# Kernel tuning notes

Hardware: AMD Instinct MI355X
Metric: run time of the kernel (lower is better)

## Reference

```python
"""Hybrid bidirectional encoder trunk (Hymba-style parallel head groups), DEPTH layers,
applied with the same weights to two request groups.

Each layer: [macaron half-step SwiGLU FFN] -> [parallel mixer: windowed GQA attention with
per-head sink logits || FNet 2-D Fourier mixing over channel groups] -> [macaron half-step SwiGLU FFN].
Every sub-layer: sandwich RMSNorm (pre and post) with adaLN shift/scale/gate from the conditioning c.

Inputs:  x_prompt (BATCH, SEQ, D_MODEL), x_sample (DEC_BATCH, DEC_SEQ, D_MODEL),
         c_prompt (BATCH, D_MODEL), c_sample (DEC_BATCH, D_MODEL), weights stacked over DEPTH.
Outputs: (y_prompt (BATCH, SEQ, D_MODEL), y_sample (DEC_BATCH, DEC_SEQ, D_MODEL)).
"""
import jax, jax.numpy as jnp
from jax import lax

D_MODEL = 2048
BATCH = 1
SEQ = 8192
DEPTH = 2
DEC_BATCH = 4
DEC_SEQ = 8192

MIX_WIDTH = D_MODEL
HEAD_DIM = 128
ATTN_WIDTH = MIX_WIDTH // 2
N_Q_HEADS = ATTN_WIDTH // HEAD_DIM
N_KV_HEADS = 2
Q_PER_KV = N_Q_HEADS // N_KV_HEADS
KV_WIDTH = N_KV_HEADS * HEAD_DIM
FOURIER_WIDTH = MIX_WIDTH - ATTN_WIDTH
N_FOURIER_GROUPS = 8
FOURIER_GROUP_DIM = FOURIER_WIDTH // N_FOURIER_GROUPS
IN_PROJ_WIDTH = ATTN_WIDTH + 2 * KV_WIDTH + FOURIER_WIDTH
WINDOW = 128
BLOCK = 128
ROPE_THETA = 10000.0
D_FF = 5632
N_SUBLAYERS = 3
N_MOD = 3
RMS_EPS = 1e-6
MOD_SCALE = 0.1
NEG_INF = -1e30


def rms_norm(x, g):
    xf = x.astype(jnp.float32)
    y = xf * lax.rsqrt(jnp.mean(xf * xf, axis=-1, keepdims=True) + RMS_EPS)
    return (y * g.astype(jnp.float32)).astype(x.dtype)


def rope_tables(seq_len):
    inv_freq = ROPE_THETA ** (-jnp.arange(0, HEAD_DIM, 2, dtype=jnp.float32) / HEAD_DIM)
    ang = jnp.arange(seq_len, dtype=jnp.float32)[:, None] * inv_freq[None, :]
    return jnp.cos(ang), jnp.sin(ang)


def apply_rope(t, cos, sin):
    tf = t.astype(jnp.float32)
    t1, t2 = tf[..., : HEAD_DIM // 2], tf[..., HEAD_DIM // 2:]
    c = cos[None, :, None, :]
    s = sin[None, :, None, :]
    return jnp.concatenate([t1 * c - t2 * s, t1 * s + t2 * c], axis=-1).astype(t.dtype)


def band_mask(seq_len):
    nb = seq_len // BLOCK
    n = jnp.arange(nb)[:, None, None]
    i = jnp.arange(BLOCK)[None, :, None]
    j = jnp.arange(3 * BLOCK)[None, None, :]
    qpos = n * BLOCK + i
    kpos = (n - 1) * BLOCK + j
    return (jnp.abs(qpos - kpos) <= WINDOW) & (kpos >= 0) & (kpos < seq_len)


def windowed_gqa_attention(q, k, v, sink, cos, sin, mask):
    B, S, _ = q.shape
    nb = S // BLOCK
    q = apply_rope(q.reshape(B, S, N_Q_HEADS, HEAD_DIM), cos, sin)
    k = apply_rope(k.reshape(B, S, N_KV_HEADS, HEAD_DIM), cos, sin)
    v = v.reshape(B, S, N_KV_HEADS, HEAD_DIM)
    qb = q.reshape(B, nb, BLOCK, N_KV_HEADS, Q_PER_KV, HEAD_DIM)

    def band(t):
        tp = jnp.pad(t, ((0, 0), (BLOCK, BLOCK), (0, 0), (0, 0)))
        tp = tp.reshape(B, nb + 2, BLOCK, N_KV_HEADS, HEAD_DIM)
        return jnp.concatenate([tp[:, :-2], tp[:, 1:-1], tp[:, 2:]], axis=2)

    kb, vb = band(k), band(v)
    scores = jnp.einsum('bnqhgd,bnkhd->bnhgqk', qb, kb,
                        preferred_element_type=jnp.float32) * (HEAD_DIM ** -0.5)
    scores = jnp.where(mask[None, :, None, None], scores, NEG_INF)
    sink_l = sink.astype(jnp.float32).reshape(1, 1, N_KV_HEADS, Q_PER_KV, 1, 1)
    m = jnp.maximum(jnp.max(scores, axis=-1, keepdims=True), sink_l)
    p = jnp.exp(scores - m)
    probs = p / (jnp.sum(p, axis=-1, keepdims=True) + jnp.exp(sink_l - m))
    out = jnp.einsum('bnhgqk,bnkhd->bnqhgd', probs.astype(v.dtype), vb)
    return out.reshape(B, S, ATTN_WIDTH)


def fourier_mix(u, w_lin):
    B, S, _ = u.shape
    ug = u.reshape(B, S, N_FOURIER_GROUPS, FOURIER_GROUP_DIM).astype(jnp.float32)
    f = jnp.fft.fft2(ug, axes=(1, 3), norm='ortho').real.astype(u.dtype)
    out = jnp.einsum('bsgc,gce->bsge', f, w_lin)
    return out.reshape(B, S, FOURIER_WIDTH)


def swiglu(h, w_gate, w_up, w_down):
    return (jax.nn.silu(h @ w_gate) * (h @ w_up)) @ w_down


def encoder_trunk(x, c, w_mod, b_mod, pre_g, post_g, ffn_w_gate, ffn_w_up, ffn_w_down,
                  w_in, attn_sink, fourier_w, branch_g, w_out):
    B, S, D = x.shape
    cos, sin = rope_tables(S)
    mask = band_mask(S)
    c_act = jax.nn.silu(c)
    for l in range(DEPTH):
        mod = (c_act @ w_mod[l] + b_mod[l]).reshape(B, N_SUBLAYERS, N_MOD, D)

        def pre(xx, j):
            shift = mod[:, j, 0][:, None, :]
            scale = mod[:, j, 1][:, None, :]
            return rms_norm(xx, pre_g[l, j]) * (1.0 + scale) + shift

        def post(xx, y, j, weight):
            gate = mod[:, j, 2][:, None, :]
            return xx + weight * (1.0 + gate) * rms_norm(y, post_g[l, j])

        h = pre(x, 0)
        x = post(x, swiglu(h, ffn_w_gate[l, 0], ffn_w_up[l, 0], ffn_w_down[l, 0]), 0, 0.5)

        h = pre(x, 1)
        proj = h @ w_in[l]
        q = proj[..., :ATTN_WIDTH]
        k = proj[..., ATTN_WIDTH:ATTN_WIDTH + KV_WIDTH]
        v = proj[..., ATTN_WIDTH + KV_WIDTH:ATTN_WIDTH + 2 * KV_WIDTH]
        u = proj[..., ATTN_WIDTH + 2 * KV_WIDTH:]
        a_out = rms_norm(windowed_gqa_attention(q, k, v, attn_sink[l], cos, sin, mask), branch_g[l, 0])
        f_out = rms_norm(fourier_mix(u, fourier_w[l]), branch_g[l, 1])
        y = jnp.concatenate([a_out, f_out], axis=-1) @ w_out[l]
        x = post(x, y, 1, 1.0)

        h = pre(x, 2)
        x = post(x, swiglu(h, ffn_w_gate[l, 1], ffn_w_up[l, 1], ffn_w_down[l, 1]), 2, 0.5)
    return x


def setup_inputs(seed: int = 0) -> dict:
    key = jax.random.key(seed)
    ks = jax.random.split(key, 18)
    f32 = jnp.float32

    def nrm(k, shape, scale):
        return jax.random.normal(k, shape, f32) * scale

    return {
        "x_prompt": nrm(ks[0], (BATCH, SEQ, D_MODEL), 1.0),
        "x_sample": nrm(ks[1], (DEC_BATCH, DEC_SEQ, D_MODEL), 1.0),
        "c_prompt": nrm(ks[2], (BATCH, D_MODEL), 1.0),
        "c_sample": nrm(ks[3], (DEC_BATCH, D_MODEL), 1.0),
        "w_mod": nrm(ks[4], (DEPTH, D_MODEL, N_SUBLAYERS * N_MOD * D_MODEL), MOD_SCALE * D_MODEL ** -0.5),
        "b_mod": nrm(ks[5], (DEPTH, N_SUBLAYERS * N_MOD * D_MODEL), 0.01),
        "pre_g": 1.0 + nrm(ks[6], (DEPTH, N_SUBLAYERS, D_MODEL), 0.05),
        "post_g": 1.0 + nrm(ks[7], (DEPTH, N_SUBLAYERS, D_MODEL), 0.05),
        "ffn_w_gate": nrm(ks[8], (DEPTH, 2, D_MODEL, D_FF), D_MODEL ** -0.5),
        "ffn_w_up": nrm(ks[9], (DEPTH, 2, D_MODEL, D_FF), D_MODEL ** -0.5),
        "ffn_w_down": nrm(ks[10], (DEPTH, 2, D_FF, D_MODEL), D_FF ** -0.5),
        "w_in": nrm(ks[11], (DEPTH, D_MODEL, IN_PROJ_WIDTH), D_MODEL ** -0.5),
        "attn_sink": nrm(ks[12], (DEPTH, N_Q_HEADS), 0.5),
        "fourier_w": nrm(ks[13], (DEPTH, N_FOURIER_GROUPS, FOURIER_GROUP_DIM, FOURIER_GROUP_DIM), FOURIER_GROUP_DIM ** -0.5),
        "branch_g": 1.0 + nrm(ks[14], (DEPTH, 2, ATTN_WIDTH), 0.05),
        "w_out": nrm(ks[15], (DEPTH, MIX_WIDTH, D_MODEL), MIX_WIDTH ** -0.5),
    }


def reference(x_prompt, x_sample, c_prompt, c_sample, w_mod, b_mod, pre_g, post_g,
              ffn_w_gate, ffn_w_up, ffn_w_down, w_in, attn_sink, fourier_w, branch_g, w_out):
    y_prompt = encoder_trunk(x_prompt, c_prompt, w_mod, b_mod, pre_g, post_g, ffn_w_gate, ffn_w_up,
                             ffn_w_down, w_in, attn_sink, fourier_w, branch_g, w_out)
    y_sample = encoder_trunk(x_sample, c_sample, w_mod, b_mod, pre_g, post_g, ffn_w_gate, ffn_w_up,
                             ffn_w_down, w_in, attn_sink, fourier_w, branch_g, w_out)
    return (y_prompt, y_sample)
```

## Files before the change

### kernel.hip

```cpp
#include <hip/hip_runtime.h>
#include <cstdio>
#include <cstdint>

#define LAS __attribute__((address_space(3)))
#define GAS __attribute__((address_space(1)))
typedef unsigned short bf16;
typedef short bf16x8 __attribute__((ext_vector_type(8)));
typedef float f32x4 __attribute__((ext_vector_type(4)));
typedef float f32x2 __attribute__((ext_vector_type(2)));
typedef unsigned u32x4 __attribute__((ext_vector_type(4)));
typedef int i32x4 __attribute__((ext_vector_type(4)));
typedef unsigned u32x2 __attribute__((ext_vector_type(2)));
typedef GAS unsigned gu32;

constexpr int DM = 2048, SEQ = 8192, NSEQ = 5, M = NSEQ * SEQ, DFF = 5632, DEPTH = 2;
constexpr int NQ = 1024, NKV = 256, NIN = 2560, NMOD = 18432;
constexpr float RMS_EPS = 1e-6f;
constexpr float QSCALE = 0.08838834764831845f * 1.4426950408889634f;
constexpr float LOG2E = 1.4426950408889634f;
constexpr int NWAVES = 8, NTHREADS = 512;

constexpr size_t MiB = 1u << 20;
constexpr size_t WS_CTL = 0, CTL_ZERO_BYTES = 1 * MiB;
constexpr size_t WS_AMAX = 262144;
constexpr size_t WS_COEF = 1 * MiB;
constexpr size_t WS_SA = WS_COEF + 768 * 1024;
constexpr size_t WS_ROPE = 2 * MiB;
constexpr size_t WS_D1 = 6 * MiB;
constexpr size_t WS_D2 = 6 * MiB + 65536;
constexpr size_t WS_WCS = 7 * MiB;
constexpr size_t WS_W = 9 * MiB;
constexpr size_t W_GU = 0;
constexpr size_t W_D = W_GU + (size_t)2 * 11264 * 2048 * 2;
constexpr size_t W_QK = W_D + (size_t)2 * 2048 * 5632 * 2;
constexpr size_t W_V = W_QK + (size_t)2304 * 2048 * 2;
constexpr size_t W_Z = W_V + (size_t)256 * 2048 * 2;
constexpr size_t W_O = W_Z + (size_t)1024 * 2048 * 2;
constexpr size_t W_LAYER = W_O + (size_t)2048 * 2048 * 2;
static_assert(W_LAYER == 154 * MiB, "weights per layer");
constexpr size_t WS_X = WS_W + 2 * W_LAYER;
constexpr size_t WS_Y = WS_X + 160 * MiB;
constexpr size_t WS_BIG = WS_Y + 160 * MiB;
constexpr size_t WS_Q = WS_BIG, WS_KB = WS_BIG + 80 * MiB, WS_VT = WS_BIG + 100 * MiB, WS_Z1 = WS_BIG + 120 * MiB, WS_Y2 = WS_BIG + 280 * MiB, WS_U = WS_Y2;
constexpr size_t WS_END = WS_BIG + 440 * MiB;
static_assert((size_t)M * DFF * 2 == 440 * MiB && (size_t)M * DM * 2 == 160 * MiB, "sizes");

constexpr int RING_BYTES = 131072;
constexpr int LDSCTL_OFF = 147456, MISC_OFF = LDSCTL_OFF + 320, SSQ_OFF = LDSCTL_OFF + 512;
constexpr int LDS_BYTES = 147456 + 2048;

#define LDS_WAIT() asm volatile("s_waitcnt lgkmcnt(0)" ::: "memory")
#define VM_WAIT() asm volatile("s_waitcnt vmcnt(0)" ::: "memory")
__device__ __forceinline__ unsigned f2bf(float f) { unsigned u = __builtin_bit_cast(unsigned, f); return (u + 0x7fffu + ((u >> 16) & 1u)) >> 16; }
__device__ __forceinline__ unsigned pk2(float lo, float hi) { return f2bf(lo) | (f2bf(hi) << 16); }
__device__ __forceinline__ float bflo(unsigned w) { return __builtin_bit_cast(float, w << 16); }
__device__ __forceinline__ float bfhi(unsigned w) { return __builtin_bit_cast(float, w & 0xffff0000u); }
__device__ __forceinline__ unsigned cvt_pk_bf16(float lo, float hi) { unsigned r; asm volatile("v_cvt_pk_bf16_f32 %0, %1, %2" : "=v"(r) : "v"(lo), "v"(hi)); return r; }

__device__ __forceinline__ int lane_fresh() { int l; asm volatile("v_mbcnt_lo_u32_b32 %0, -1, 0\n\tv_mbcnt_hi_u32_b32 %0, -1, %0" : "=v"(l)); return l; }
__device__ __forceinline__ size_t opaque_zero() { size_t z = 0; asm volatile("" : "+s"(z)); return z; }
namespace pg8 {
constexpr int BM = 256, BK = 64, HALF = 128, HTB = HALF * BK * 2, STAGE_BYTES = 8 * HTB, NXCD = 8, WGM = 4;
__host__ __device__ __forceinline__ int lds_byte(int r, int c) { const int st = (r >> 4) * 2 + (c >> 5), rr = r & 15, cc = c & 31, ob = rr * 64 + cc * 2; return st * 1024 + (ob ^ (((ob >> 9) & 1) << 5)); }
__host__ __device__ __forceinline__ void stage_rc(int b, int& R, int& C) { const int st = b / 1024, sb = b % 1024, swz = sb ^ (((sb >> 9) & 1) << 5); R = (st >> 1) * 16 + swz / 64; C = (st & 1) * 32 + (swz % 64) / 2; }
__host__ __device__ __forceinline__ int perm32(int rho) { const int n = rho >> 4, i = rho & 15; return 8 * (i >> 2) + 4 * n + (i & 3); }

struct Unit { int pm, pn; };
struct StaticOrder {
    int nM, nN, nwg, G, c;
    __device__ void init(int Mr, int Nc, int G_, int c_) { nM = Mr / BM; nN = Nc / BM; nwg = nM * nN; G = G_; c = c_; }
    __device__ bool next(int i, Unit& u) const {
        const long L = (long)i * G + c; if (L >= nwg) return false;
        int wgid = (int)L; { const int q = nwg / NXCD, r = nwg % NXCD, xcd = wgid % NXCD, off = wgid / NXCD; wgid = (xcd < r ? xcd * (q + 1) : r * (q + 1) + (xcd - r) * q) + off; }
        const int nig = WGM * nN, gid = wgid / nig, fm = gid * WGM, gsz = (nM - fm) < WGM ? (nM - fm) : WGM;
        u.pm = fm + ((wgid % nig) % gsz); u.pn = (wgid % nig) / gsz; return true;
    }
};

struct XcdColsOrder {
    int G, c;
    __device__ void init(int G_, int c_) { G = G_; c = c_; }
    __device__ bool next(int i, Unit& u) const {
        const long L = (long)i * G + c; if (L >= 7040) return false;
        const int xcd = (int)L & 7, off = (int)L >> 3; int p, t;
        if ((xcd & 1) == 0) { if (off < 480) { p = off / 6; t = off % 6; } else { const int o = off - 480; p = 80 + o / 5; t = o % 5; } }
        else { if (off < 400) { p = off / 5; t = off % 5; } else { const int o = off - 400; p = 80 + o / 6; t = o % 6; } }
        u.pm = p; u.pn = (t < 5) ? xcd + 8 * t : 40 + (xcd >> 1); return true;
    }
};

struct GeoPlain {
    const char* A; const char* B; int K;
    __device__ __forceinline__ int nt() const { return K / BK; }
    __device__ __forceinline__ const char* a_base(const Unit& u) const { return A + (size_t)u.pm * BM * K * 2; }
    __device__ __forceinline__ const char* b_base(const Unit& u) const { return B + (size_t)u.pn * BM * K * 2; }
    __device__ __forceinline__ unsigned a_off(int R, int C) const { return (unsigned)(R * K + C) * 2u; }
    __device__ __forceinline__ unsigned b_off(int R, int C) const { return (unsigned)(R * K + C) * 2u; }
    __device__ __forceinline__ size_t a_hstep() const { return (size_t)HALF * K * 2; }
    __device__ __forceinline__ size_t b_hstep() const { return (size_t)HALF * K * 2; }
    __device__ __forceinline__ size_t a_kstep() const { return BK * 2; }
    __device__ __forceinline__ size_t b_kstep() const { return BK * 2; }
};
struct GeoP1 {
    const char* A; const char* B;
    __device__ __forceinline__ int nt() const { return 2; }
    __device__ __forceinline__ const char* a_base(const Unit& u) const { return A + (size_t)u.pm * 256 * 128 * 2; }
    __device__ __forceinline__ const char* b_base(const Unit& u) const { return B + ((size_t)(u.pn >> 5) * SEQ + 4 * (u.pn & 31)) * 1024 * 2 + (size_t)u.pm * 128 * 2; }
    __device__ __forceinline__ unsigned a_off(int R, int C) const { return (unsigned)(R * 128 + C) * 2u; }
    __device__ __forceinline__ unsigned b_off(int R, int C) const { return (unsigned)((128 * (R & 63) + (R >> 6)) * 1024 + C) * 2u; }
    __device__ __forceinline__ size_t a_hstep() const { return (size_t)HALF * 128 * 2; }
    __device__ __forceinline__ size_t b_hstep() const { return (size_t)2 * 1024 * 2; }
    __device__ __forceinline__ size_t a_kstep() const { return BK * 2; }
    __device__ __forceinline__ size_t b_kstep() const { return BK * 2; }
};
struct GeoP2 {
    const char* A; const char* B;
    __device__ __forceinline__ int nt() const { return 2; }
    __device__ __forceinline__ const char* a_base(const Unit&) const { return A + opaque_zero(); }
    __device__ __forceinline__ const char* b_base(const Unit& u) const { const int ep = u.pn & 63, g = (u.pn >> 6) & 7, b = u.pn >> 9; return B + ((size_t)(g * 256 + 2 * ep) * M + (size_t)b * SEQ) * 2; }
    __device__ __forceinline__ unsigned a_off(int R, int C) const { return (unsigned)(R * 128 + C) * 2u; }
    __device__ __forceinline__ unsigned b_off(int R, int C) const { return (unsigned)(R * 64 + C) * 2u; }
    __device__ __forceinline__ size_t a_hstep() const { return (size_t)HALF * 128 * 2; }
    __device__ __forceinline__ size_t b_hstep() const { return (size_t)M * 2; }
    __device__ __forceinline__ size_t a_kstep() const { return BK * 2; }
    __device__ __forceinline__ size_t b_kstep() const { return (size_t)128 * M * 2; }
};

struct EpiSwiGLU8;
template <class E> struct AccT { using T = f32x4; static constexpr bool I8 = false; };
template <> struct AccT<EpiSwiGLU8> { using T = i32x4; static constexpr bool I8 = true; };
template <class Epi, class Geo, class Ord>
__device__ __forceinline__ void gemm_phase(LAS unsigned char* lds, const int wid_in, const Geo geo, const Ord& S, const Epi& E) {
    int wid = wid_in; asm volatile("" : "+s"(wid));
    const int lane = lane_fresh(), tid = wid * 64 + lane, wr = wid >> 2, wc = wid & 3, fr = lane & 15, fq = lane >> 4;
    const int nt = geo.nt();
    unsigned voffA[2], voffB[2];
#pragma unroll
    for (int i = 0; i < 2; ++i) { int R, C; stage_rc(tid * 16 + i * 8192, R, C); const int Rb = (R & ~31) + perm32(R & 31);
        voffA[i] = geo.a_off(R, C); voffB[i] = geo.b_off(Rb, C); }
    const size_t kstepA = geo.a_kstep(), kstepB = geo.b_kstep(), hstepA = geo.a_hstep(), hstepB = geo.b_hstep();
    const unsigned ldsw = (unsigned)wid * 1024u;
    const int aoff = lds_byte(wr * 64 + fr, fq * 8), boff = lds_byte(wc * 32 + fr, fq * 8);
#define PG8_SA(b, h) (((b) * 2 + (h)) * HTB)
#define PG8_SB(b, h) ((4 + (b) * 2 + (h)) * HTB)
#define PG8_STAGE(bufoff, gbase, voff) do { _Pragma("unroll") for (int _i = 0; _i < 2; ++_i) \
        __builtin_amdgcn_global_load_lds((const unsigned*)((const char*)(gbase) + (voff)[_i]), (LAS unsigned*)(lds + (bufoff) + ldsw + _i * 8192), 16, 0, 0); } while (0)
#define PG8_LDA(dst, b, h) do { _Pragma("unroll") for (int m = 0; m < 4; ++m) _Pragma("unroll") for (int k = 0; k < 2; ++k) dst[m][k] = *(const LAS bf16x8*)(lds + PG8_SA(b, h) + aoff + m * 2048 + k * 1024); } while (0)
#define PG8_LDB(dst, b, h) do { _Pragma("unroll") for (int n = 0; n < 2; ++n) _Pragma("unroll") for (int k = 0; k < 2; ++k) dst[n][k] = *(const LAS bf16x8*)(lds + PG8_SB(b, h) + boff + n * 2048 + k * 1024); } while (0)
#define PG8_MMA(ai, bj, At, Bt) do { if constexpr ((ai) == 1 && Epi::SKIP_AI1) break; __builtin_amdgcn_s_setprio(1); _Pragma("unroll") for (int m = 0; m < 4; ++m) _Pragma("unroll") for (int n = 0; n < 2; ++n) _Pragma("unroll") for (int k = 0; k < 2; ++k) \
        { if constexpr (AccT<Epi>::I8) acc[ai][bj][m][n] = __builtin_amdgcn_mfma_i32_16x16x64_i8(__builtin_bit_cast(i32x4, Bt[n][k]), __builtin_bit_cast(i32x4, At[m][k]), acc[ai][bj][m][n], 0, 0, 0); \
          else acc[ai][bj][m][n] = __builtin_amdgcn_mfma_f32_16x16x32_bf16(Bt[n][k], At[m][k], acc[ai][bj][m][n], 0, 0, 0); } __builtin_amdgcn_s_setprio(0); } while (0)
#define PG8_WAIT_V(n) asm volatile("s_waitcnt vmcnt(" #n ")" ::: "memory")
#define PG8_WAIT_L(n) asm volatile("s_waitcnt lgkmcnt(" #n ")" ::: "memory")
#define PG8_BAR __builtin_amdgcn_s_barrier()
#define PG8_SCHED __builtin_amdgcn_sched_barrier(0)
    Unit cur, nxt; int ui = 0;
    if (!S.next(0, cur)) return;
    typedef typename AccT<Epi>::T acc_t;
    acc_t acc[2][2][4][2];
#pragma unroll
    for (int a = 0; a < 2; ++a)
#pragma unroll
        for (int b = 0; b < 2; ++b)
// ... 79 lines not shown
#pragma unroll
            for (int m = 0; m < 4; ++m) { bf16* rowp = O + (size_t)(row0 + ai * HALF + m * 16) * DFF + col0;
                const f32x4 g0 = acc[ai][0][m][0], g1 = acc[ai][0][m][1], u0 = acc[ai][1][m][0], u1 = acc[ai][1][m][1];
                u32x4 w; w.x = cvt_pk_bf16(silu_mul(g0[0], u0[0]), silu_mul(g0[1], u0[1])); w.y = cvt_pk_bf16(silu_mul(g0[2], u0[2]), silu_mul(g0[3], u0[3]));
                w.z = cvt_pk_bf16(silu_mul(g1[0], u1[0]), silu_mul(g1[1], u1[1])); w.w = cvt_pk_bf16(silu_mul(g1[2], u1[2]), silu_mul(g1[3], u1[3]));
                *(u32x4*)rowp = w; }
    }
};
struct EpiSwiGLU8 {
    static constexpr bool SKIP_AI1 = false;
    bf16* O; const float* SA; const unsigned* AM;
    __device__ __forceinline__ void operator()(const i32x4 (&acc)[2][2][4][2], const Unit& u, int wr, int wc, int fr, int fq) const {
        const int row0 = u.pm * BM + wr * 64 + fr, col0 = u.pn * HALF + wc * 32 + 8 * fq, cw = u.pn * BM + wc * 32 + 8 * fq;
        f32x4 sg[2], su[2]; float sa[2][4];
#pragma unroll
        for (int n = 0; n < 2; ++n) { sg[n] = __builtin_bit_cast(f32x4, *(const u32x4*)(AM + cw + 4 * n)); su[n] = __builtin_bit_cast(f32x4, *(const u32x4*)(AM + cw + HALF + 4 * n)); }
#pragma unroll
        for (int ai = 0; ai < 2; ++ai)
#pragma unroll
            for (int m = 0; m < 4; ++m) sa[ai][m] = SA[row0 + ai * HALF + m * 16];
#pragma unroll
        for (int n = 0; n < 2; ++n) { sg[n] *= (1.0f / 127.0f); su[n] *= (1.0f / 127.0f); }
#pragma unroll
        for (int ai = 0; ai < 2; ++ai)
#pragma unroll
            for (int m = 0; m < 4; ++m) { bf16* rowp = O + (size_t)(row0 + ai * HALF + m * 16) * DFF + col0; const float s = sa[ai][m];
                const f32x4 g0 = __builtin_convertvector(acc[ai][0][m][0], f32x4) * (sg[0] * s), g1 = __builtin_convertvector(acc[ai][0][m][1], f32x4) * (sg[1] * s);
                const f32x4 u0 = __builtin_convertvector(acc[ai][1][m][0], f32x4) * (su[0] * s), u1 = __builtin_convertvector(acc[ai][1][m][1], f32x4) * (su[1] * s);
                u32x4 w; w.x = cvt_pk_bf16(silu_mul(g0[0], u0[0]), silu_mul(g0[1], u0[1])); w.y = cvt_pk_bf16(silu_mul(g0[2], u0[2]), silu_mul(g0[3], u0[3]));
                w.z = cvt_pk_bf16(silu_mul(g1[0], u1[0]), silu_mul(g1[1], u1[1])); w.w = cvt_pk_bf16(silu_mul(g1[2], u1[2]), silu_mul(g1[3], u1[3]));
                *(u32x4*)rowp = w; }
    }
};
struct EpiRope {
    static constexpr bool SKIP_AI1 = false;
    static constexpr bool HOOK = false;
    bf16* Q; bf16* KB; const float* COS; const float* SIN; bf16* U;
    __device__ __forceinline__ void operator()(const f32x4 (&acc)[2][2][4][2], const Unit& u, int wr, int wc, int fr, int fq) const {
        if (u.pn >= 5) {
            const int row0u = u.pm * BM + wr * 64 + fr, col0 = (u.pn - 5) * BM + wc * 32 + 8 * fq;
#pragma unroll
            for (int ai = 0; ai < 2; ++ai)
#pragma unroll
                for (int m = 0; m < 4; ++m) { bf16* rowp = U + (size_t)(row0u + ai * HALF + m * 16) * 1024 + col0;
#pragma unroll
                    for (int bj = 0; bj < 2; ++bj) { const f32x4 v0 = acc[ai][bj][m][0], v1 = acc[ai][bj][m][1];
                        u32x4 w; w.x = cvt_pk_bf16(v0[0], v0[1]); w.y = cvt_pk_bf16(v0[2], v0[3]); w.z = cvt_pk_bf16(v1[0], v1[1]); w.w = cvt_pk_bf16(v1[2], v1[3]);
                        *(u32x4*)(rowp + bj * HALF) = w; } }
            return;
        }
        const int row0 = u.pm * BM + wr * 64 + fr, hsel = wc >> 1, d0 = 32 * (wc & 1) + 8 * fq;
        const bool isq = u.pn < 4; const float sc = isq ? QSCALE : 1.0f;
        bf16* base = isq ? Q + (2 * u.pn + hsel) * 128 + d0 : KB + hsel * 128 + d0; const size_t ld = isq ? NQ : NKV;
#pragma unroll
        for (int ai = 0; ai < 2; ++ai) {
            f32x4 c0[4], c1[4], s0[4], s1[4];
#pragma unroll
            for (int m = 0; m < 4; ++m) { const int pos = (row0 + ai * HALF + m * 16) & (SEQ - 1);
                c0[m] = *(const f32x4*)(COS + pos * 64 + d0); c1[m] = *(const f32x4*)(COS + pos * 64 + d0 + 4); s0[m] = *(const f32x4*)(SIN + pos * 64 + d0); s1[m] = *(const f32x4*)(SIN + pos * 64 + d0 + 4); }
            u32x4 w1[4], w2[4];
#pragma unroll
            for (int m = 0; m < 4; ++m) {
                const f32x4 a0 = acc[ai][0][m][0], a1 = acc[ai][0][m][1], b0 = acc[ai][1][m][0], b1 = acc[ai][1][m][1];
                const f32x4 o10 = (a0 * c0[m] - b0 * s0[m]) * sc, o11 = (a1 * c1[m] - b1 * s1[m]) * sc, o20 = (a0 * s0[m] + b0 * c0[m]) * sc, o21 = (a1 * s1[m] + b1 * c1[m]) * sc;
                w1[m].x = cvt_pk_bf16(o10[0], o10[1]); w1[m].y = cvt_pk_bf16(o10[2], o10[3]); w1[m].z = cvt_pk_bf16(o11[0], o11[1]); w1[m].w = cvt_pk_bf16(o11[2], o11[3]);
                w2[m].x = cvt_pk_bf16(o20[0], o20[1]); w2[m].y = cvt_pk_bf16(o20[2], o20[3]); w2[m].z = cvt_pk_bf16(o21[0], o21[1]); w2[m].w = cvt_pk_bf16(o21[2], o21[3]); }
// ... 94 lines not shown
            asm volatile("s_waitcnt vmcnt(0)" ::: "memory");
        } else {
            XB_SPIN(xb_ld(&bar[XB_XGEN(b.x)]) == gen, bar);
            __builtin_amdgcn_fence(__ATOMIC_ACQUIRE, "agent");
            asm volatile("s_waitcnt vmcnt(0)" ::: "memory");
        }
    }
    __syncthreads();
}

struct Args { const float* in[16]; float* out; unsigned char* ws; };
struct Frame {
    LAS unsigned char* lds; int tid, lane, wave, G, bid;
    const float *x_prompt, *x_sample, *c_prompt, *c_sample, *w_mod, *b_mod, *pre_g, *post_g, *w_gate, *w_up, *w_down, *w_in, *sink, *four_w, *branch_g, *w_out;
    bf16* XB; bf16* HB; float* OUT; unsigned char* ws;
};
__device__ __forceinline__ float shfl_xor_l(float v, int mask, int lane) { return __builtin_bit_cast(float, __builtin_amdgcn_ds_bpermute((lane ^ mask) << 2, __builtin_bit_cast(int, v))); }
__device__ __forceinline__ float wave_sum(float v, int lane) {
#pragma unroll
    for (int o = 1; o < 64; o <<= 1) v += shfl_xor_l(v, o, lane);
    return v;
}

__device__ __forceinline__ float wave_max(float v, int lane) {
#pragma unroll
    for (int o = 1; o < 64; o <<= 1) v = fmaxf(v, shfl_xor_l(v, o, lane));
    return v;
}
__device__ __forceinline__ unsigned q8_pack(float a, float b, float c, float d, float inv) {
    const unsigned ua = __float_as_uint(fmaf(a, inv, 12582912.0f)), ub = __float_as_uint(fmaf(b, inv, 12582912.0f)), uc = __float_as_uint(fmaf(c, inv, 12582912.0f)), ud = __float_as_uint(fmaf(d, inv, 12582912.0f));
    return __builtin_amdgcn_perm(__builtin_amdgcn_perm(ud, uc, 0x0c0c0400u), __builtin_amdgcn_perm(ub, ua, 0x0c0c0400u), 0x05040100u);
}

__device__ __forceinline__ void transpose_item(const float* W, size_t ldw, int K, bf16* WT, int dest_row0, int k0, int n0, LAS float* scr, int lane) {
#pragma unroll 8
    for (int i = 0; i < 32; ++i) { const int kk = 2 * i + (lane >> 5); scr[kk * 33 + (lane & 31)] = W[(size_t)(k0 + kk) * ldw + n0 + (lane & 31)]; }
    LDS_WAIT(); asm volatile("" ::: "memory");
    const int c = lane & 7;
#pragma unroll
    for (int j = 0; j < 4; ++j) { const int n = (lane >> 3) + 8 * j; const LAS float* s = scr + (8 * c) * 33 + n;
        u32x4 o; o.x = pk2(s[0 * 33], s[1 * 33]); o.y = pk2(s[2 * 33], s[3 * 33]); o.z = pk2(s[4 * 33], s[5 * 33]); o.w = pk2(s[6 * 33], s[7 * 33]);
        *(GAS u32x4*)(WT + (size_t)(dest_row0 + n) * K + k0 + 8 * c) = o; }
    LDS_WAIT(); asm volatile("" ::: "memory");
}
__device__ __forceinline__ void quant_item(const float* W, const unsigned* AM, unsigned char* W8T, int dest_row0, int k0, int n0, LAS float* scr, int lane) {
#pragma unroll 8
    for (int i = 0; i < 32; ++i) { const int kk = 2 * i + (lane >> 5); scr[kk * 33 + (lane & 31)] = W[(size_t)(k0 + kk) * DFF + n0 + (lane & 31)]; }
    const int n = lane >> 1, hf = lane & 1;
    const float am = __uint_as_float(AM[dest_row0 + n]), inv = am > 0.f ? 127.0f / am : 0.f;
    LDS_WAIT(); asm volatile("" ::: "memory");
    const LAS float* t = scr + (32 * hf) * 33 + n;
    u32x4 o0, o1;
    o0.x = q8_pack(t[0 * 33], t[1 * 33], t[2 * 33], t[3 * 33], inv);     o0.y = q8_pack(t[4 * 33], t[5 * 33], t[6 * 33], t[7 * 33], inv);
    o0.z = q8_pack(t[8 * 33], t[9 * 33], t[10 * 33], t[11 * 33], inv);   o0.w = q8_pack(t[12 * 33], t[13 * 33], t[14 * 33], t[15 * 33], inv);
    o1.x = q8_pack(t[16 * 33], t[17 * 33], t[18 * 33], t[19 * 33], inv); o1.y = q8_pack(t[20 * 33], t[21 * 33], t[22 * 33], t[23 * 33], inv);
    o1.z = q8_pack(t[24 * 33], t[25 * 33], t[26 * 33], t[27 * 33], inv); o1.w = q8_pack(t[28 * 33], t[29 * 33], t[30 * 33], t[31 * 33], inv);
    GAS unsigned char* dst = (GAS unsigned char*)(W8T + (size_t)(dest_row0 + n) * DM + k0 + 32 * hf);
    *(GAS u32x4*)dst = o0; *(GAS u32x4*)(dst + 16) = o1;
    LDS_WAIT(); asm volatile("" ::: "memory");
}
__device__ __forceinline__ bf16* wptr(Frame& F, int l, size_t off) { return (bf16*)(F.ws + WS_W + (size_t)l * W_LAYER + off); }

__device__ __forceinline__ void p0a(Frame& F) {
    {
        LAS float* sc = (LAS float*)F.lds;
        LAS float* red = (LAS float*)(F.lds + 40960);
        bool have_c = false;
        for (int it = F.bid; it < 144; it += F.G) {
            if (!have_c) {
                for (int i = F.tid; i < 5 * 2048; i += NTHREADS) { const int b = i >> 11, k = i & 2047; const float c = (b == 0) ? F.c_prompt[k] : F.c_sample[(b - 1) * 2048 + k]; sc[i] = c / (1.0f + __expf(-c)); }
// ... 42 lines not shown
                const int n = chunk * 256 + F.tid;
                atomicMax(AM + (size_t)lf * 11264 + 256 * (n >> 7) + (up ? 128 : 0) + (n & 127), __float_as_uint(v)); }
            __syncthreads();
        }
    }
    const int gt = F.bid * NTHREADS + F.tid, NGT = F.G * NTHREADS;
    for (int i = gt; i < SEQ * 64; i += NGT) { const int pos = i >> 6, k = i & 63; const float inv = (float)pow(10000.0, -(double)(2 * k) / 128.0); const float ang = (float)pos * inv;
        double sd, cd; sincos((double)ang, &sd, &cd); ((float*)(F.ws + WS_ROPE))[i] = (float)cd; ((float*)(F.ws + WS_ROPE + 2 * MiB))[i] = (float)sd; }
    for (int i = gt; i < 256 * 128; i += NGT) { const int R = i >> 7, c = i & 127, pp = R >> 7, kk = R & 127, part = c >> 6, s1 = c & 63; float v = 0.f;
        if (kk < 64) { const float fr = (float)((kk * s1) & 63) * (2.0f / 64.0f); const float cv = cospif(fr), sv = sinpif(fr); v = (pp == part) ? cv : (pp == 0 ? sv : -sv); v *= 0.125f; }
        ((bf16*)(F.ws + WS_D1))[i] = (bf16)f2bf(v); }
    for (int i = gt; i < 256 * 256; i += NGT) { const int R = i >> 8, c = i & 255, pp = c >> 7, s2 = c & 127; float v = 0.f;
        if (R < 128) { const float fr = (float)((R * s2) & 127) * (2.0f / 128.0f); v = (pp == 0 ? cospif(fr) : sinpif(fr)) * 0.08838834764831845f; }
        ((bf16*)(F.ws + WS_D2))[i] = (bf16)f2bf(v); }
    {
        LAS float* tab = (LAS float*)F.lds;
        if (F.tid < 128) { const float fr = (float)F.tid * (2.0f / 128.0f); tab[F.tid] = cospif(fr); tab[128 + F.tid] = sinpif(fr); }
        __syncthreads();
        for (int i = gt; i < 2 * 8 * 128 * 256; i += NGT) { const int e2 = i & 255, c = (i >> 8) & 127, lg = i >> 15; const int e = e2 & 127; const bool im = e2 >= 128;
            const float* wl = F.four_w + (size_t)lg * 128 * 128 + e; float s = 0.f;
#pragma unroll 8
            for (int m = 0; m < 128; ++m) s += tab[(im ? 128 : 0) + ((m * c) & 127)] * wl[m * 128];
            ((bf16*)(F.ws + WS_WCS))[((size_t)lg * 256 + e2) * 128 + c] = (bf16)f2bf((im ? -s : s) * 0.08838834764831845f); }
        __syncthreads();
    }
    {
        LAS float* scr = (LAS float*)(F.lds + F.wave * 16384);
        const int gw = F.bid * NWAVES + F.wave, NGW = F.G * NWAVES;
        constexpr int I_D = 2 * 88 * 64, I_QK = 32 * 72, I_V = 32 * 8, I_O = 32 * 64;
        constexpr int I_L = I_D + I_QK + I_V + I_O;
        for (int it = gw; it < 2 * I_L; it += NGW) {
            const int l = it / I_L; int r = it % I_L;
            if (r < I_D) { const int fi = r / (88 * 64), q = r % (88 * 64), kb = q / 64, nb = q % 64;
                transpose_item(F.w_down + (size_t)(l * 2 + fi) * DFF * DM, DM, DFF, wptr(F, l, W_D) + (size_t)fi * 2048 * 5632, nb * 32, kb * 64, nb * 32, scr, F.lane); continue; }
            r -= I_D;
            if (r < I_QK) { const int kb = r / 72, nb = r % 72; int n0 = nb * 32; int dest;
                if (nb >= 40) { dest = n0; n0 += 256; }
                else if (n0 < 1024) { const int head = n0 >> 7, half = (n0 >> 6) & 1, x = n0 & 63; dest = 256 * (head >> 1) + 128 * half + 64 * (head & 1) + x; }
                else { const int q = n0 - 1024, hs = q >> 7, half = (q >> 6) & 1, x = q & 63; dest = 1024 + 128 * half + 64 * hs + x; }
                transpose_item(F.w_in + (size_t)l * DM * NIN, NIN, DM, wptr(F, l, W_QK), dest, kb * 64, n0, scr, F.lane); continue; }
            r -= I_QK;
            if (r < I_V) { const int kb = r / 8, nb = r % 8;
                transpose_item(F.w_in + (size_t)l * DM * NIN, NIN, DM, wptr(F, l, W_V), nb * 32, kb * 64, 1280 + nb * 32, scr, F.lane); continue; }
            r -= I_V;
            { const int kb = r / 64, nb = r % 64;
                transpose_item(F.w_out + (size_t)l * DM * DM, DM, DM, wptr(F, l, W_O), nb * 32, kb * 64, nb * 32, scr, F.lane); }
        }
    }
}

__device__ __forceinline__ void p0b_quant(Frame& F) {
    LAS float* scr = (LAS float*)(F.lds + 65536 + F.wave * 8704);
    const int gw = F.bid * NWAVES + F.wave, NGW = F.G * NWAVES;
    constexpr int I_M = 32 * 176;
    for (int it = gw; it < 8 * I_M; it += NGW) {
        const int mat = it / I_M, q = it % I_M, kb = q / 176, nb = q % 176, n0 = nb * 32, up = mat & 1, lf = mat >> 1, l = lf >> 1, fi = lf & 1;
        quant_item((up ? F.w_up : F.w_gate) + (size_t)lf * DM * DFF, (const unsigned*)(F.ws + WS_AMAX) + (size_t)lf * 11264,
                   (unsigned char*)wptr(F, l, W_GU) + (size_t)fi * 11264 * 2048, 256 * (n0 >> 7) + (up ? 128 : 0) + (n0 & 127), kb * 64, n0, scr, F.lane);
    }
}

struct NormRow { f32x4 x[8]; u32x2 y[8]; };
__device__ __forceinline__ void norm_load(Frame& F, NormRow& R, int row, bool first, bool do_post) {
    if (first) { const float* xr = ((row >> 13) == 0 ? F.x_prompt + (size_t)row * DM : F.x_sample + (size_t)(row - SEQ) * DM);
#pragma unroll
        for (int j = 0; j < 8; ++j) R.x[j] = *(const f32x4*)(xr + 4 * F.lane + 256 * j);
    } else { const bf16* xr = F.XB + (size_t)row * DM + 4 * F.lane;
#pragma unroll
        for (int j = 0; j < 8; ++j) { const u32x2 v = *(const u32x2*)(xr + 256 * j); R.x[j] = (f32x4){bflo(v.x), bfhi(v.x), bflo(v.y), bfhi(v.y)}; } }
    if (do_post) { const bf16* yr = (const bf16*)(F.ws + WS_Y) + (size_t)row * DM + 4 * F.lane;
#pragma unroll
        for (int j = 0; j < 8; ++j) R.y[j] = *(const u32x2*)(yr + 256 * j); }
}
__device__ __forceinline__ void norm_row(Frame& F, NormRow& R, int row, bool first, bool do_post, bool do_pre, bool q8, const LAS float* cf) {
    if (do_post) {
        float ss = 0.f;
#pragma unroll
        for (int j = 0; j < 8; ++j) { const float a = bflo(R.y[j].x), bb = bfhi(R.y[j].x), c = bflo(R.y[j].y), d = bfhi(R.y[j].y); ss += (a * a + bb * bb) + (c * c + d * d); }
        const float r = 1.0f / sqrtf(wave_sum(ss, F.lane) * (1.0f / DM) + RMS_EPS);
#pragma unroll
        for (int j = 0; j < 8; ++j) { const f32x4 y = (f32x4){bflo(R.y[j].x), bfhi(R.y[j].x), bflo(R.y[j].y), bfhi(R.y[j].y)}; R.x[j] += *(const LAS f32x4*)(cf + 4 * F.lane + 256 * j) * (y * r); }
    }
    if (!do_pre) {
        float* xo = F.OUT + (size_t)row * DM + 4 * F.lane;
#pragma unroll
        for (int j = 0; j < 8; ++j) *(f32x4*)(xo + 256 * j) = R.x[j];
    } else {
        bf16* xo = F.XB + (size_t)row * DM + 4 * F.lane;
#pragma unroll
        for (int j = 0; j < 8; ++j) { u32x2 w; w.x = pk2(R.x[j][0], R.x[j][1]); w.y = pk2(R.x[j][2], R.x[j][3]); *(u32x2*)(xo + 256 * j) = w; }
    }
// ... 214 lines not shown
        bf16* op = MIX + (tok0 + q0 + c) * DM + h * 128 + 4 * q;
#pragma unroll
        for (int dt = 0; dt < 8; ++dt) { const f32x4 g = gv[dt]; const f32x4 v0 = o0[dt] * r0 * g, v1 = o1[dt] * r1 * g;
            u32x2 w0, w1; w0.x = pk2(v0[0], v0[1]); w0.y = pk2(v0[2], v0[3]); w1.x = pk2(v1[0], v1[1]); w1.y = pk2(v1[2], v1[3]);
            *(u32x2*)(op + 16 * dt) = w0; *(u32x2*)(op + (size_t)16 * DM + 16 * dt) = w1; }
        LDS_WAIT();
    }
    VM_WAIT(); __syncthreads();
}

__global__ void __launch_bounds__(NTHREADS, 2) fwd_kernel(Args args) {
    extern __shared__ __attribute__((aligned(16))) unsigned char lds_raw[];
    Frame F;
    F.lds = (LAS unsigned char*)lds_raw;
    F.tid = threadIdx.x; F.lane = F.tid & 63; F.wave = __builtin_amdgcn_readfirstlane(F.tid >> 6); F.G = gridDim.x; F.bid = blockIdx.x;
    F.x_prompt = args.in[0]; F.x_sample = args.in[1]; F.c_prompt = args.in[2]; F.c_sample = args.in[3]; F.w_mod = args.in[4]; F.b_mod = args.in[5]; F.pre_g = args.in[6]; F.post_g = args.in[7];
    F.w_gate = args.in[8]; F.w_up = args.in[9]; F.w_down = args.in[10]; F.w_in = args.in[11]; F.sink = args.in[12]; F.four_w = args.in[13]; F.branch_g = args.in[14]; F.w_out = args.in[15];
    F.OUT = args.out; F.HB = (bf16*)args.out; F.ws = args.ws; F.XB = (bf16*)(args.ws + WS_X);
    volatile LAS unsigned* MISC = (volatile LAS unsigned*)(F.lds + MISC_OFF);
    for (int u = F.tid; u < (LDS_BYTES - LDSCTL_OFF) / 4; u += NTHREADS) ((LAS unsigned*)(F.lds + LDSCTL_OFF))[u] = 0u;
    __syncthreads();
    (void)xcd_barrier_post((unsigned*)(F.ws + WS_CTL) + 4096, MISC + 8);
#define GRID_BAR() do { XcdBarrier b2_; b2_.bar = (unsigned*)(args.ws + opaque_zero()) + 4096; b2_.x = xb_xcc_id(); b2_.st = (volatile LAS unsigned*)(F.lds + MISC_OFF) + 8; xcd_barrier(b2_, F.wave == 0 && lane_fresh() == 0); } while (0)

    p0a(F);
    GRID_BAR();
    p0b_quant(F);
    norm_phase(F, true, false, 0, true, 0, true);
    GRID_BAR();

    for (int hs = 0; hs < 2 * DEPTH; ++hs) {
        const int l = hs >> 1, fi = hs & 1;
        F.ws = args.ws + opaque_zero(); { int b_ = blockIdx.x, g_ = gridDim.x; asm volatile("" : "+s"(b_), "+s"(g_)); F.bid = b_; F.G = g_; }
        {
            pg8::GeoPlain geo{(const char*)F.HB, (const char*)wptr(F, l, W_GU) + (size_t)fi * 11264 * 2048, DM / 2};
            pg8::XcdColsOrder S; S.init(F.G, F.bid);
            pg8::EpiSwiGLU8 E{(bf16*)(F.ws + WS_BIG), (const float*)(F.ws + WS_SA), (const unsigned*)(F.ws + WS_AMAX) + (size_t)(l * 2 + fi) * 11264};
            pg8::gemm_phase(F.lds, F.wave, geo, S, E);
        }
        GRID_BAR();
        {
            pg8::GeoPlain geo{(const char*)(F.ws + WS_BIG), (const char*)(wptr(F, l, W_D) + (size_t)fi * 2048 * 5632), DFF};
            pg8::StaticOrder S; S.init(M, DM, F.G, F.bid);
            pg8::EpiBf16 E{(bf16*)(F.ws + WS_Y), (size_t)DM};
            pg8::gemm_phase(F.lds, F.wave, geo, S, E);
        }
        GRID_BAR();
        if (fi == 0) {
            norm_phase(F, false, true, l * 3 + 0, true, l * 3 + 1, false);
            GRID_BAR();
            {
                pg8::GeoPlain geo{(const char*)F.HB, (const char*)wptr(F, l, W_QK), DM};
                pg8::StaticOrder S; S.init(M, 2304, F.G, F.bid);
                pg8::EpiRope E{(bf16*)(F.ws + WS_Q), (bf16*)(F.ws + WS_KB), (const float*)(F.ws + WS_ROPE), (const float*)(F.ws + WS_ROPE + 2 * MiB), (bf16*)(F.ws + WS_U)};
                pg8::gemm_phase(F.lds, F.wave, geo, S, E);
            }
            {
                pg8::GeoPlain geo{(const char*)wptr(F, l, W_V), (const char*)F.HB, DM};
                pg8::StaticOrder S; S.init(256, M, F.G, (F.bid + 96) % F.G);
                pg8::EpiBf16 E{(bf16*)(F.ws + WS_VT), (size_t)M};
                pg8::gemm_phase(F.lds, F.wave, geo, S, E);
            }
            GRID_BAR();
            attn_phase(F, l);
            {
                pg8::GeoP1 geo{(const char*)(F.ws + WS_WCS) + (size_t)l * 8 * 256 * 128 * 2, (const char*)(F.ws + WS_U)};
                pg8::StaticOrder S; S.init(2048, M, F.G, F.bid);
                pg8::EpiBf16 E{(bf16*)(F.ws + WS_Z1), (size_t)M};
                pg8::gemm_phase(F.lds, F.wave, geo, S, E);
            }
            GRID_BAR();
            {
                pg8::GeoP2 geo{(const char*)(F.ws + WS_D1), (const char*)(F.ws + WS_Z1)};
                pg8::StaticOrder S; S.init(256, 2560 * 256, F.G, F.bid);
                pg8::EpiTwiddle E{(bf16*)(F.ws + WS_Y2)};
                pg8::gemm_phase(F.lds, F.wave, geo, S, E);
            }
            GRID_BAR();
            {
                pg8::GeoPlain geo{(const char*)(F.ws + WS_D2), (const char*)(F.ws + WS_Y2), 256};
// ... 43 lines not shown
```

Measured before the change: 9.582 ms.

## Quantize layer-1 FFN down projection to int8 with Hadamard-rotated activations and weights

For the second layer, the FFN down-projection now runs in int8. Down weights are Hadamard-rotated and quantized per output channel at setup, and the SwiGLU hidden activations get a per-row Hadamard transform and int8 quantization in the gate/up epilogue. A per-row scale is derived from the first column tile's RMS, which needs an extra grid-wide phase (column 0 first, then the remaining tiles). The aim is to halve down-GEMM operand bytes and use faster int8 MFMA, at the cost of an extra barrier, epilogue work, and accuracy risk from the clip-based scale estimate. The gate/up tile ordering for layer 0 also switches from the XCD-column order back to the static order.

```diff
diff --git a/kernel.hip b/kernel.hip
--- a/kernel.hip
+++ b/kernel.hip
@@ -23,14 +23,17 @@
 constexpr size_t MiB = 1u << 20;
 constexpr size_t WS_CTL = 0, CTL_ZERO_BYTES = 1 * MiB;
 constexpr size_t WS_AMAX = 262144;
+constexpr size_t WS_AMAXD = 458752;
 constexpr size_t WS_COEF = 1 * MiB;
 constexpr size_t WS_SA = WS_COEF + 768 * 1024;
 constexpr size_t WS_ROPE = 2 * MiB;
 constexpr size_t WS_D1 = 6 * MiB;
 constexpr size_t WS_D2 = 6 * MiB + 65536;
+constexpr size_t WS_S2 = 6 * MiB + 262144;
 constexpr size_t WS_WCS = 7 * MiB;
 constexpr size_t WS_W = 9 * MiB;
 constexpr size_t W_GU = 0;
+constexpr size_t W_D8 = W_GU + (size_t)2 * 11264 * 2048;
 constexpr size_t W_D = W_GU + (size_t)2 * 11264 * 2048 * 2;
 constexpr size_t W_QK = W_D + (size_t)2 * 2048 * 5632 * 2;
 constexpr size_t W_V = W_QK + (size_t)2304 * 2048 * 2;
@@ -77,16 +80,13 @@
     }
 };
 
-struct XcdColsOrder {
+struct Col0Order {
     int G, c;
-    __device__ void init(int G_, int c_) { G = G_; c = c_; }
-    __device__ bool next(int i, Unit& u) const {
-        const long L = (long)i * G + c; if (L >= 7040) return false;
-        const int xcd = (int)L & 7, off = (int)L >> 3; int p, t;
-        if ((xcd & 1) == 0) { if (off < 480) { p = off / 6; t = off % 6; } else { const int o = off - 480; p = 80 + o / 5; t = o % 5; } }
-        else { if (off < 400) { p = off / 5; t = off % 5; } else { const int o = off - 400; p = 80 + o / 6; t = o % 6; } }
-        u.pm = p; u.pn = (t < 5) ? xcd + 8 * t : 40 + (xcd >> 1); return true;
-    }
+    __device__ bool next(int i, Unit& u) const { const long L = (long)i * G + c; if (L >= 160) return false; u.pm = (int)L; u.pn = 0; return true; }
+};
+struct ShiftOrder {
+    StaticOrder S;
+    __device__ bool next(int i, Unit& u) const { if (!S.next(i, u)) return false; u.pn += 1; return true; }
 };
 
 struct GeoPlain {
@@ -126,9 +126,12 @@
     __device__ __forceinline__ size_t b_kstep() const { return (size_t)128 * M * 2; }
 };
 
-struct EpiSwiGLU8;
+struct EpiSwiGLU8; template <bool FIRST> struct EpiSwiGLU8Q; struct EpiBf16S;
 template <class E> struct AccT { using T = f32x4; static constexpr bool I8 = false; };
 template <> struct AccT<EpiSwiGLU8> { using T = i32x4; static constexpr bool I8 = true; };
+template <> struct AccT<EpiSwiGLU8Q<true>> { using T = i32x4; static constexpr bool I8 = true; };
+template <> struct AccT<EpiSwiGLU8Q<false>> { using T = i32x4; static constexpr bool I8 = true; };
+template <> struct AccT<EpiBf16S> { using T = i32x4; static constexpr bool I8 = true; };
 template <class Epi, class Geo, class Ord>
 __device__ __forceinline__ void gemm_phase(LAS unsigned char* lds, const int wid_in, const Geo geo, const Ord& S, const Epi& E) {
     int wid = wid_in; asm volatile("" : "+s"(wid));
@@ -274,6 +277,96 @@
                 *(u32x4*)rowp = w; }
     }
 };
+__device__ __forceinline__ float xlane(float v, int mask, int lane) { return __builtin_bit_cast(float, __builtin_amdgcn_ds_bpermute((lane ^ mask) << 2, __builtin_bit_cast(int, v))); }
+__device__ __forceinline__ unsigned q8c_pack(float a, float b, float c, float d, float inv) {
+    const unsigned ua = __float_as_uint(__builtin_amdgcn_fmed3f(a * inv, -127.0f, 127.0f) + 12582912.0f), ub = __float_as_uint(__builtin_amdgcn_fmed3f(b * inv, -127.0f, 127.0f) + 12582912.0f);
+    const unsigned uc = __float_as_uint(__builtin_amdgcn_fmed3f(c * inv, -127.0f, 127.0f) + 12582912.0f), ud = __float_as_uint(__builtin_amdgcn_fmed3f(d * inv, -127.0f, 127.0f) + 12582912.0f);
+    return __builtin_amdgcn_perm(__builtin_amdgcn_perm(ud, uc, 0x0c0c0400u), __builtin_amdgcn_perm(ub, ua, 0x0c0c0400u), 0x05040100u);
+}
+constexpr float Q2_CLIP = 6.0f;
+template <bool FIRST>
+struct EpiSwiGLU8Q {
+    static constexpr bool SKIP_AI1 = false;
+    unsigned char* O8; const float* SA; const unsigned* AM; float* S2; LAS float* xl;
+    __device__ __forceinline__ void row8(float (&h)[8], const i32x4& ag0, const i32x4& ag1, const i32x4& au0, const i32x4& au1, const f32x4 (&sg)[2], const f32x4 (&su)[2], float s, int lane) const {
+        const f32x4 g0 = __builtin_convertvector(ag0, f32x4) * (sg[0] * s), g1 = __builtin_convertvector(ag1, f32x4) * (sg[1] * s);
+        const f32x4 u0 = __builtin_convertvector(au0, f32x4) * (su[0] * s), u1 = __builtin_convertvector(au1, f32x4) * (su[1] * s);
+        h[0] = silu_mul(g0[0], u0[0]); h[1] = silu_mul(g0[1], u0[1]); h[2] = silu_mul(g0[2], u0[2]); h[3] = silu_mul(g0[3], u0[3]);
+        h[4] = silu_mul(g1[0], u1[0]); h[5] = silu_mul(g1[1], u1[1]); h[6] = silu_mul(g1[2], u1[2]); h[7] = silu_mul(g1[3], u1[3]);
+#pragma unroll
+        for (int st = 1; st < 8; st <<= 1)
+#pragma unroll
+            for (int j = 0; j < 8; ++j) if ((j & st) == 0) { const float a = h[j], b = h[j | st]; h[j] = a + b; h[j | st] = a - b; }
+#pragma unroll
+        for (int mk = 16; mk < 64; mk <<= 1)
+#pragma unroll
+            for (int j = 0; j < 8; ++j) { const float p = xlane(h[j], mk, lane); h[j] = (lane & mk) ? p - h[j] : h[j] + p; }
+    }
+    __device__ __forceinline__ void operator()(const i32x4 (&acc)[2][2][4][2], const Unit& u, int wr, int wc, int fr, int fq) const {
+        const int lane = fr + 16 * fq;
+        const int row0 = u.pm * BM + wr * 64 + fr, col0 = u.pn * HALF + wc * 32 + 8 * fq, cw = u.pn * BM + wc * 32 + 8 * fq;
+        f32x4 sg[2], su[2]; float sa[2][4], inv[2][4];
+#pragma unroll
+        for (int n = 0; n < 2; ++n) { sg[n] = __builtin_bit_cast(f32x4, *(const u32x4*)(AM + cw + 4 * n)); su[n] = __builtin_bit_cast(f32x4, *(const u32x4*)(AM + cw + HALF + 4 * n)); }
+#pragma unroll
+        for (int ai = 0; ai < 2; ++ai)
+#pragma unroll
+            for (int m = 0; m < 4; ++m) { sa[ai][m] = SA[row0 + ai * HALF + m * 16]; if constexpr (!FIRST) inv[ai][m] = S2[row0 + ai * HALF + m * 16]; }
+#pragma unroll
+        for (int n = 0; n < 2; ++n) { sg[n] *= (1.0f / 127.0f); su[n] *= (1.0f / 127.0f); }
+        if constexpr (FIRST) {
+#pragma unroll
+            for (int ai = 0; ai < 2; ++ai)
+#pragma unroll
+                for (int m = 0; m < 4; ++m) { float h[8]; row8(h, acc[ai][0][m][0], acc[ai][0][m][1], acc[ai][1][m][0], acc[ai][1][m][1], sg, su, sa[ai][m], lane);
+                    float ss = (h[0] * h[0] + h[1] * h[1]) + (h[2] * h[2] + h[3] * h[3]) + (h[4] * h[4] + h[5] * h[5]) + (h[6] * h[6] + h[7] * h[7]);
+                    ss += xlane(ss, 16, lane); ss += xlane(ss, 32, lane);
+                    if (fq == 0) xl[(ai * HALF + wr * 64 + m * 16 + fr) * 4 + wc] = ss; }
+            asm volatile("s_waitcnt lgkmcnt(0)" ::: "memory"); __builtin_amdgcn_s_barrier();
+#pragma unroll
+            for (int ai = 0; ai < 2; ++ai)
+#pragma unroll
+                for (int m = 0; m < 4; ++m) { const f32x4 t = *(const LAS f32x4*)(xl + (ai * HALF + wr * 64 + m * 16 + fr) * 4);
+                    const float sc = Q2_CLIP * (1.0f / 127.0f) * sqrtf(((t[0] + t[1]) + (t[2] + t[3])) * (1.0f / 128.0f));
+                    inv[ai][m] = sc; if (wc == 0 && fq == 0) S2[row0 + ai * HALF + m * 16] = sc; }
+        }
+#pragma unroll
+        for (int ai = 0; ai < 2; ++ai)
+#pragma unroll
+            for (int m = 0; m < 4; ++m) { float h[8]; row8(h, acc[ai][0][m][0], acc[ai][0][m][1], acc[ai][1][m][0], acc[ai][1][m][1], sg, su, sa[ai][m], lane);
+                const float iv = inv[ai][m] > 0.f ? __builtin_amdgcn_rcpf(inv[ai][m]) : 0.f;
+                u32x2 w; w.x = q8c_pack(h[0], h[1], h[2], h[3], iv); w.y = q8c_pack(h[4], h[5], h[6], h[7], iv);
+                *(u32x2*)(O8 + (size_t)(row0 + ai * HALF + m * 16) * DFF + col0) = w; }
+    }
+};
+struct EpiBf16S {
+    static constexpr bool SKIP_AI1 = false;
+    bf16* O; const float* S2; const unsigned* AMD;
+    __device__ __forceinline__ void operator()(const i32x4 (&acc)[2][2][4][2], const Unit& u, int wr, int wc, int fr, int fq) const {
+        const int row0 = u.pm * BM + wr * 64 + fr, col0 = u.pn * BM + wc * 32 + 8 * fq;
+        f32x4 sw[2][2]; float sr[2][4];
+#pragma unroll
+        for (int bj = 0; bj < 2; ++bj)
+#pragma unroll
+            for (int n = 0; n < 2; ++n) sw[bj][n] = __builtin_bit_cast(f32x4, *(const u32x4*)(AMD + col0 + bj * HALF + 4 * n));
+#pragma unroll
+        for (int ai = 0; ai < 2; ++ai)
+#pragma unroll
+            for (int m = 0; m < 4; ++m) sr[ai][m] = S2[row0 + ai * HALF + m * 16];
+#pragma unroll
+        for (int bj = 0; bj < 2; ++bj)
+#pragma unroll
+            for (int n = 0; n < 2; ++n) sw[bj][n] *= (1.0f / (127.0f * 32.0f));
+#pragma unroll
+        for (int ai = 0; ai < 2; ++ai)
+#pragma unroll
+            for (int m = 0; m < 4; ++m) { bf16* rowp = O + (size_t)(row0 + ai * HALF + m * 16) * DM + col0; const float s = sr[ai][m];
+#pragma unroll
+                for (int bj = 0; bj < 2; ++bj) { const f32x4 v0 = __builtin_convertvector(acc[ai][bj][m][0], f32x4) * (sw[bj][0] * s), v1 = __builtin_convertvector(acc[ai][bj][m][1], f32x4) * (sw[bj][1] * s);
+                    u32x4 w; w.x = cvt_pk_bf16(v0[0], v0[1]); w.y = cvt_pk_bf16(v0[2], v0[3]); w.z = cvt_pk_bf16(v1[0], v1[1]); w.w = cvt_pk_bf16(v1[2], v1[3]);
+                    *(u32x4*)(rowp + bj * HALF) = w; } }
+    }
+};
 struct EpiRope {
     static constexpr bool SKIP_AI1 = false;
     static constexpr bool HOOK = false;
@@ -434,10 +527,26 @@
     return __builtin_amdgcn_perm(__builtin_amdgcn_perm(ud, uc, 0x0c0c0400u), __builtin_amdgcn_perm(ub, ua, 0x0c0c0400u), 0x05040100u);
 }
 
-__device__ __forceinline__ void transpose_item(const float* W, size_t ldw, int K, bf16* WT, int dest_row0, int k0, int n0, LAS float* scr, int lane) {
+__device__ __forceinline__ void transpose_item(const float* W, size_t ldw, int K, bf16* WT, int dest_row0, int k0, int n0, LAS float* scr, int lane, unsigned* AMD = nullptr) {
 #pragma unroll 8
     for (int i = 0; i < 32; ++i) { const int kk = 2 * i + (lane >> 5); scr[kk * 33 + (lane & 31)] = W[(size_t)(k0 + kk) * ldw + n0 + (lane & 31)]; }
     LDS_WAIT(); asm volatile("" ::: "memory");
+    if (AMD) {
+        LAS float* t = scr + (32 * (lane >> 5)) * 33 + (lane & 31);
+        float v[32];
+#pragma unroll
+        for (int j = 0; j < 32; ++j) v[j] = t[j * 33];
+#pragma unroll
+        for (int st = 1; st < 32; st <<= 1)
+#pragma unroll
+            for (int j = 0; j < 32; ++j) if ((j & st) == 0) { const float a = v[j], b = v[j | st]; v[j] = a + b; v[j | st] = a - b; }
+        float mx = 0.f;
+#pragma unroll
+        for (int j = 0; j < 32; ++j) { t[j * 33] = v[j]; mx = fmaxf(mx, fabsf(v[j])); }
+        mx = fmaxf(mx, shfl_xor_l(mx, 32, lane));
+        if (lane < 32) atomicMax(AMD + dest_row0 + lane, __float_as_uint(mx));
+        LDS_WAIT(); asm volatile("" ::: "memory");
+    }
     const int c = lane & 7;
 #pragma unroll
     for (int j = 0; j < 4; ++j) { const int n = (lane >> 3) + 8 * j; const LAS float* s = scr + (8 * c) * 33 + n;
@@ -546,7 +655,8 @@
         for (int it = gw; it < 2 * I_L; it += NGW) {
             const int l = it / I_L; int r = it % I_L;
             if (r < I_D) { const int fi = r / (88 * 64), q = r % (88 * 64), kb = q / 64, nb = q % 64;
-                transpose_item(F.w_down + (size_t)(l * 2 + fi) * DFF * DM, DM, DFF, wptr(F, l, W_D) + (size_t)fi * 2048 * 5632, nb * 32, kb * 64, nb * 32, scr, F.lane); continue; }
+                transpose_item(F.w_down + (size_t)(l * 2 + fi) * DFF * DM, DM, DFF, wptr(F, l, W_D) + (size_t)fi * 2048 * 5632, nb * 32, kb * 64, nb * 32, scr, F.lane,
+                               l == 1 ? (unsigned*)(F.ws + WS_AMAXD) + fi * 2048 : nullptr); continue; }
             r -= I_D;
             if (r < I_QK) { const int kb = r / 72, nb = r % 72; int n0 = nb * 32; int dest;
                 if (nb >= 40) { dest = n0; n0 += 256; }
@@ -571,6 +681,17 @@
         const int mat = it / I_M, q = it % I_M, kb = q / 176, nb = q % 176, n0 = nb * 32, up = mat & 1, lf = mat >> 1, l = lf >> 1, fi = lf & 1;
         quant_item((up ? F.w_up : F.w_gate) + (size_t)lf * DM * DFF, (const unsigned*)(F.ws + WS_AMAX) + (size_t)lf * 11264,
                    (unsigned char*)wptr(F, l, W_GU) + (size_t)fi * 11264 * 2048, 256 * (n0 >> 7) + (up ? 128 : 0) + (n0 & 127), kb * 64, n0, scr, F.lane);
+    }
+    for (int it = gw; it < 2 * 2048; it += NGW) {
+        const unsigned char* src = (const unsigned char*)wptr(F, 1, W_D) + (size_t)it * 5632 * 2;
+        unsigned char* dst = (unsigned char*)wptr(F, 1, W_D8) + (size_t)it * 5632;
+        const float am = __uint_as_float(((const unsigned*)(F.ws + WS_AMAXD))[it]), inv = am > 0.f ? 127.0f / am : 0.f;
+        u32x4 v[11];
+#pragma unroll
+        for (int j = 0; j < 11; ++j) v[j] = *(const u32x4*)(src + (size_t)(j * 64 + F.lane) * 16);
+#pragma unroll
+        for (int j = 0; j < 11; ++j) { u32x2 w; w.x = pg8::q8c_pack(bflo(v[j].x), bfhi(v[j].x), bflo(v[j].y), bfhi(v[j].y), inv); w.y = pg8::q8c_pack(bflo(v[j].z), bfhi(v[j].z), bflo(v[j].w), bfhi(v[j].w), inv);
+            *(u32x2*)(dst + (size_t)(j * 64 + F.lane) * 8) = w; }
     }
 }
 
@@ -851,9 +972,10 @@
     for (int hs = 0; hs < 2 * DEPTH; ++hs) {
         const int l = hs >> 1, fi = hs & 1;
         F.ws = args.ws + opaque_zero(); { int b_ = blockIdx.x, g_ = gridDim.x; asm volatile("" : "+s"(b_), "+s"(g_)); F.bid = b_; F.G = g_; }
+        if (l == 0) {
         {
             pg8::GeoPlain geo{(const char*)F.HB, (const char*)wptr(F, l, W_GU) + (size_t)fi * 11264 * 2048, DM / 2};
-            pg8::XcdColsOrder S; S.init(F.G, F.bid);
+            pg8::StaticOrder S; S.init(M, 11264, F.G, F.bid);
             pg8::EpiSwiGLU8 E{(bf16*)(F.ws + WS_BIG), (const float*)(F.ws + WS_SA), (const unsigned*)(F.ws + WS_AMAX) + (size_t)(l * 2 + fi) * 11264};
             pg8::gemm_phase(F.lds, F.wave, geo, S, E);
         }
@@ -865,6 +987,29 @@
             pg8::gemm_phase(F.lds, F.wave, geo, S, E);
         }
         GRID_BAR();
+        } else {
+        {
+            pg8::GeoPlain geo{(const char*)F.HB, (const char*)wptr(F, l, W_GU) + (size_t)fi * 11264 * 2048, DM / 2};
+            pg8::Col0Order S{F.G, F.bid};
+            pg8::EpiSwiGLU8Q<true> E{F.ws + WS_BIG, (const float*)(F.ws + WS_SA), (const unsigned*)(F.ws + WS_AMAX) + (size_t)(l * 2 + fi) * 11264, (float*)(F.ws + WS_S2), (LAS float*)(F.lds + RING_BYTES)};
+            pg8::gemm_phase(F.lds, F.wave, geo, S, E);
+        }
+        GRID_BAR();
+        {
+            pg8::GeoPlain geo{(const char*)F.HB, (const char*)wptr(F, l, W_GU) + (size_t)fi * 11264 * 2048, DM / 2};
+            pg8::ShiftOrder S; S.S.init(M, 11264 - 256, F.G, F.bid);
+            pg8::EpiSwiGLU8Q<false> E{F.ws + WS_BIG, (const float*)(F.ws + WS_SA), (const unsigned*)(F.ws + WS_AMAX) + (size_t)(l * 2 + fi) * 11264, (float*)(F.ws + WS_S2), (LAS float*)(F.lds + RING_BYTES)};
+            pg8::gemm_phase(F.lds, F.wave, geo, S, E);
+        }
+        GRID_BAR();
+        {
+            pg8::GeoPlain geo{(const char*)(F.ws + WS_BIG), (const char*)wptr(F, l, W_D8) + (size_t)fi * 2048 * 5632, DFF / 2};
+            pg8::StaticOrder S; S.init(M, DM, F.G, F.bid);
+            pg8::EpiBf16S E{(bf16*)(F.ws + WS_Y), (const float*)(F.ws + WS_S2), (const unsigned*)(F.ws + WS_AMAXD) + fi * 2048};
+            pg8::gemm_phase(F.lds, F.wave, geo, S, E);
+        }
+        GRID_BAR();
+        }
         if (fi == 0) {
             norm_phase(F, false, true, l * 3 + 0, true, l * 3 + 1, false);
             GRID_BAR();
```

Measured after the change: 9.258 ms. 1.03x faster.
